# Kernel optimization log

Measured on AMD Instinct MI355X. Metric: run time of the kernel, lower is better.

The kernel has to match this reference:

```python
"""Two-layer hybrid streaming-encoder trunk with parallel head groups per layer.

Each layer: pre-RMSNorm -> ONE combined input projection whose columns are split
into a chunked-band relative-bias attention group (8 heads x 64, QK-norm) and a
chunked gMLP spatial-gating group (8 channel groups x 64) -> per-group output
RMSNorm -> concatenation -> ONE output projection -> residual; then pre-RMSNorm
SwiGLU FFN -> residual. All mixing is chunk-causal with CHUNK = 64 frames.

Inputs:  x (BATCH, SEQ, D_MODEL) float32 plus per-layer parameters stacked on a
         leading DEPTH axis.
Output:  (BATCH, SEQ, D_MODEL)
"""
import jax, jax.numpy as jnp
from jax import lax

D_MODEL = 1024
BATCH = 8
SEQ = 2048
DEPTH = 2

CHUNK = 64
MIX_WIDTH = D_MODEL
ATT_HEADS = 8
HEAD_DIM = 64
ATT_WIDTH = ATT_HEADS * HEAD_DIM
LEFT_CHUNKS = 8
BAND = (LEFT_CHUNKS + 1) * CHUNK
MAX_REL = 2 * CHUNK
GMLP_WIDTH = MIX_WIDTH - ATT_WIDTH
GMLP_GROUPS = 8
GMLP_GROUP_DIM = GMLP_WIDTH // GMLP_GROUPS
GMLP_BLOCK = 128
D_FF = ((8 * D_MODEL // 3 + 255) // 256) * 256
IN_WIDTH = 3 * ATT_WIDTH + 2 * GMLP_WIDTH
EPS = 1e-6
NEG_INF = -1e30


def rmsnorm(x, g):
    x32 = x.astype(jnp.float32)
    y = x32 * lax.rsqrt(jnp.mean(x32 * x32, axis=-1, keepdims=True) + EPS)
    return (y * g.astype(jnp.float32)).astype(x.dtype)


def band_attention(q, k, v, q_g, k_g, rel_table):
    """Chunked attention: each chunk of CHUNK queries attends to its own chunk and
    the LEFT_CHUNKS previous chunks. q,k,v: (B, S, ATT_WIDTH). rel_table: (H, 2*MAX_REL+1)."""
    B, S, _ = q.shape
    nc = S // CHUNK
    shp = (B, nc, CHUNK, ATT_HEADS, HEAD_DIM)
    q = rmsnorm(q.reshape(shp), q_g)
    k = rmsnorm(k.reshape(shp), k_g)
    v = v.reshape(shp)
    pad = ((0, 0), (LEFT_CHUNKS, 0), (0, 0), (0, 0), (0, 0))
    kp = jnp.pad(k, pad)
    vp = jnp.pad(v, pad)
    k_band = jnp.concatenate([kp[:, j:j + nc] for j in range(LEFT_CHUNKS + 1)], axis=2)
    v_band = jnp.concatenate([vp[:, j:j + nc] for j in range(LEFT_CHUNKS + 1)], axis=2)
    scores = jnp.einsum('bnqhd,bnkhd->bhnqk', q, k_band).astype(jnp.float32) * (HEAD_DIM ** -0.5)
    q_pos = LEFT_CHUNKS * CHUNK + jnp.arange(CHUNK)[:, None]
    k_pos = jnp.arange(BAND)[None, :]
    rel_idx = jnp.clip(q_pos - k_pos, -MAX_REL, MAX_REL) + MAX_REL
    bias = rel_table[:, rel_idx].astype(jnp.float32)
    scores = scores + bias[None, :, None, :, :]
    key_chunk = jnp.arange(nc)[:, None] - LEFT_CHUNKS + (jnp.arange(BAND) // CHUNK)[None, :]
    valid = key_chunk >= 0
    scores = jnp.where(valid[None, None, :, None, :], scores, NEG_INF)
    p = jax.nn.softmax(scores, axis=-1).astype(v.dtype)
    out = jnp.einsum('bhnqk,bnkhd->bnqhd', p, v_band)
    return out.reshape(B, S, ATT_WIDTH)


def spatial_gating(u, vg, norm_g, w_s, b_s):
    """gMLP spatial gating unit over blocks of GMLP_BLOCK positions, per channel group.
    u, vg: (B, S, GMLP_WIDTH); w_s: (G, T, T); b_s: (G, T)."""
    B, S, _ = u.shape
    nb = S // GMLP_BLOCK
    u = jax.nn.gelu(u)
    vg = rmsnorm(jax.nn.gelu(vg), norm_g)
    vg = vg.reshape(B, nb, GMLP_BLOCK, GMLP_GROUPS, GMLP_GROUP_DIM)
    t = jnp.arange(GMLP_BLOCK)
    mask = (t[:, None] // CHUNK) >= (t[None, :] // CHUNK)
    w = jnp.where(mask[None], w_s, jnp.zeros_like(w_s))
    mixed = jnp.einsum('gts,bnsgc->bntgc', w, vg) + b_s.T[None, None, :, :, None]
    return u * mixed.reshape(B, S, GMLP_WIDTH)


def setup_inputs(seed: int = 0) -> dict:
    key = jax.random.key(seed)
    ks = jax.random.split(key, 16)
    f32 = jnp.float32
    nrm = lambda k, shp, s: jax.random.normal(k, shp, f32) * s
    return {
        "x": nrm(ks[0], (BATCH, SEQ, D_MODEL), 1.0),
        "mix_norm_g": 1.0 + nrm(ks[1], (DEPTH, D_MODEL), 0.02),
        "w_in": nrm(ks[2], (DEPTH, D_MODEL, IN_WIDTH), D_MODEL ** -0.5),
        "q_norm_g": 1.0 + nrm(ks[3], (DEPTH, HEAD_DIM), 0.02),
        "k_norm_g": 1.0 + nrm(ks[4], (DEPTH, HEAD_DIM), 0.02),
        "rel_bias": nrm(ks[5], (DEPTH, ATT_HEADS, 2 * MAX_REL + 1), 0.1),
        "sgu_norm_g": 1.0 + nrm(ks[6], (DEPTH, GMLP_WIDTH), 0.02),
        "w_spatial": nrm(ks[7], (DEPTH, GMLP_GROUPS, GMLP_BLOCK, GMLP_BLOCK), 0.5 * GMLP_BLOCK ** -0.5),
        "b_spatial": 1.0 + nrm(ks[8], (DEPTH, GMLP_GROUPS, GMLP_BLOCK), 0.01),
        "att_out_norm_g": 1.0 + nrm(ks[9], (DEPTH, ATT_WIDTH), 0.02),
        "gmlp_out_norm_g": 1.0 + nrm(ks[10], (DEPTH, GMLP_WIDTH), 0.02),
        "w_out": nrm(ks[11], (DEPTH, MIX_WIDTH, D_MODEL), MIX_WIDTH ** -0.5),
        "ffn_norm_g": 1.0 + nrm(ks[12], (DEPTH, D_MODEL), 0.02),
        "w_ffn_in": nrm(ks[13], (DEPTH, D_MODEL, 2 * D_FF), D_MODEL ** -0.5),
        "w_ffn_out": nrm(ks[14], (DEPTH, D_FF, D_MODEL), D_FF ** -0.5),
    }


def reference(x, mix_norm_g, w_in, q_norm_g, k_norm_g, rel_bias, sgu_norm_g, w_spatial,
              b_spatial, att_out_norm_g, gmlp_out_norm_g, w_out, ffn_norm_g, w_ffn_in,
              w_ffn_out):
    split_pts = [ATT_WIDTH, 2 * ATT_WIDTH, 3 * ATT_WIDTH, 3 * ATT_WIDTH + GMLP_WIDTH]
    for l in range(DEPTH):
        h = rmsnorm(x, mix_norm_g[l])
        proj = jnp.einsum('bsd,de->bse', h, w_in[l])
        q, k, v, u, vg = jnp.split(proj, split_pts, axis=-1)
        a = band_attention(q, k, v, q_norm_g[l], k_norm_g[l], rel_bias[l])
        g = spatial_gating(u, vg, sgu_norm_g[l], w_spatial[l], b_spatial[l])
        mix = jnp.concatenate([rmsnorm(a, att_out_norm_g[l]),
                               rmsnorm(g, gmlp_out_norm_g[l])], axis=-1)
        x = x + jnp.einsum('bse,ed->bsd', mix, w_out[l])
        h = rmsnorm(x, ffn_norm_g[l])
        gate, up = jnp.split(jnp.einsum('bsd,df->bsf', h, w_ffn_in[l]), 2, axis=-1)
        x = x + jnp.einsum('bsf,fd->bsd', jax.nn.silu(gate) * up, w_ffn_out[l])
    return x
```

## Files before the change

### kernel.hip

```cpp
#include <hip/hip_runtime.h>
#include <hip/hip_cooperative_groups.h>
#include <cstdio>
#include <cstdint>
namespace cg = cooperative_groups;
namespace pg8 {
#define PG8_LAS __attribute__((address_space(3)))
typedef unsigned short bf16_t;
typedef short bf16x8 __attribute__((ext_vector_type(8)));
typedef float f32x4 __attribute__((ext_vector_type(4)));
typedef unsigned u32x4 __attribute__((ext_vector_type(4)));
constexpr int BM = 256, BK = 64, HALF = 128, HTB = HALF * BK * 2  , STAGE_BYTES = 8 * HTB, NXCD = 8, WGM = 8;

__host__ __device__ __forceinline__ int lds_byte(int r, int c) { const int st = (r >> 4) * 2 + (c >> 5), rr = r & 15, cc = c & 31, ob = rr * 64 + cc * 2; return st * 1024 + (ob ^ (((ob >> 9) & 1) << 5)); }
__host__ __device__ __forceinline__ void stage_rc(int b, int& R, int& C) { const int st = b / 1024, sb = b % 1024, swz = sb ^ (((sb >> 9) & 1) << 5); R = (st >> 1) * 16 + swz / 64; C = (st & 1) * 32 + (swz % 64) / 2; }
__host__ __device__ __forceinline__ int perm32(int rho) { const int n = rho >> 4, i = rho & 15; return 8 * (i >> 2) + 4 * n + (i & 3); }

struct Unit { int pm, pn; };
struct Gemm { const bf16_t* A; const bf16_t* Bt; int M, N, K; };

struct StaticOrder {
    int nM, nN, nwg, G, c;
    __host__ __device__ void init(int M, int N, int G_, int c_) { nM = M / BM; nN = N / BM; nwg = nM * nN; G = G_; c = c_; }
    __host__ __device__ bool next(int i, Unit& u) const {
        const long L = (long)i * G + c; if (L >= nwg) return false;
// ... 132 lines not shown
            }
    }
};
template <class Epi, class Sched, bool ALIGN_EPI = false, bool SP2 = false>
__device__ __forceinline__ void gemm_phase(PG8_LAS unsigned char* lds, const Gemm g, const Sched& S, const Epi& E) {
    int tid_l = threadIdx.x; asm volatile("" : "+v"(tid_l));
    const int tid = tid_l, wid = __builtin_amdgcn_readfirstlane(tid >> 6), lane = tid & 63, wr = wid >> 2, wc = wid & 3, fr = lane & 15, fq = lane >> 4;
    const int K = g.K, nt = K / BK;
    unsigned voffA[2], voffB[2];
#pragma unroll
    for (int i = 0; i < 2; ++i) { int R, C; stage_rc(tid * 16 + i * 8192, R, C); const int Rb = Epi::PERM ? ((R & ~31) + perm32(R & 31)) : R;
        voffA[i] = (unsigned)(R * K + C) * 2u; voffB[i] = (unsigned)(Rb * K + C) * 2u; }
    const size_t kstep = (size_t)(BK * 2);
    const size_t hstep = (size_t)HALF * K * 2;
    const size_t tstep = 2 * hstep;
    const unsigned ldsw = (unsigned)wid * 1024u;
    const int aoff = lds_byte(wr * 64 + fr, fq * 8), boff = lds_byte(wc * 32 + fr, fq * 8);
#define PG8_SA(b, h) (((b) * 2 + (h)) * HTB)
#define PG8_SB(b, h) ((4 + (b) * 2 + (h)) * HTB)
#define PG8_STAGE(bufoff, gbase, voff) do { _Pragma("unroll") for (int _i = 0; _i < 2; ++_i) \
        __builtin_amdgcn_global_load_lds((const unsigned*)((const char*)(gbase) + (voff)[_i]), (PG8_LAS unsigned*)(lds + (bufoff) + ldsw + _i * 8192), 16, 0, 0); } while (0)
#define PG8_LDA(dst, b, h) do { _Pragma("unroll") for (int m = 0; m < 4; ++m) _Pragma("unroll") for (int k = 0; k < 2; ++k) dst[m][k] = *(const PG8_LAS bf16x8*)(lds + PG8_SA(b, h) + aoff + m * 2048 + k * 1024); } while (0)
#define PG8_LDB(dst, b, h) do { _Pragma("unroll") for (int n = 0; n < 2; ++n) _Pragma("unroll") for (int k = 0; k < 2; ++k) dst[n][k] = *(const PG8_LAS bf16x8*)(lds + PG8_SB(b, h) + boff + n * 2048 + k * 1024); } while (0)
#define PG8_MMA(ai, bj, At, Bt) do { __builtin_amdgcn_s_setprio(1); _Pragma("unroll") for (int m = 0; m < 4; ++m) _Pragma("unroll") for (int n = 0; n < 2; ++n) _Pragma("unroll") for (int k = 0; k < 2; ++k) \
        acc[ai][bj][m][n] = __builtin_amdgcn_mfma_f32_16x16x32_bf16(Bt[n][k], At[m][k], acc[ai][bj][m][n], 0, 0, 0); __builtin_amdgcn_s_setprio(0); } while (0)
#define PG8_WAIT_V(n) asm volatile("s_waitcnt vmcnt(" #n ")" ::: "memory")
#define PG8_WAIT_L(n) asm volatile("s_waitcnt lgkmcnt(" #n ")" ::: "memory")
#define PG8_BAR __builtin_amdgcn_s_barrier()
#define PG8_SCHED __builtin_amdgcn_sched_barrier(0)
    Unit cur, nxt; int ui = 0;
    if (!S.next(0, cur)) return;
    f32x4 acc[2][2][4][2];
#pragma unroll
    for (int a = 0; a < 2; ++a)
#pragma unroll
        for (int b = 0; b < 2; ++b)
#pragma unroll
            for (int m = 0; m < 4; ++m)
#pragma unroll
                for (int n = 0; n < 2; ++n) acc[a][b][m][n] = (f32x4){0.f, 0.f, 0.f, 0.f};
    bf16x8 At[4][2], B0[2][2], B1[2][2];
    const char* cA = (const char*)g.A + (size_t)cur.pm * tstep; const char* cB = (const char*)g.Bt + (size_t)cur.pn * tstep;
    S.a_ready(cur);
    if constexpr (SP2) {
        PG8_STAGE(PG8_SB(0, 0), cB, voffB); PG8_STAGE(PG8_SB(0, 1), cB + hstep, voffB); PG8_STAGE(PG8_SA(0, 0), cA, voffA); PG8_STAGE(PG8_SA(0, 1), cA + hstep, voffA);
        if (wr == 1) PG8_BAR;
        PG8_WAIT_V(2); PG8_BAR;
        PG8_STAGE(PG8_SB(1, 0), cB + kstep, voffB); PG8_STAGE(PG8_SA(1, 0), cA + kstep, voffA); PG8_STAGE(PG8_SB(1, 1), cB + hstep + kstep, voffB);
        PG8_WAIT_V(6); PG8_BAR;
    } else {
        PG8_STAGE(PG8_SB(0, 0), cB, voffB); PG8_STAGE(PG8_SA(0, 0), cA, voffA); PG8_STAGE(PG8_SB(0, 1), cB + hstep, voffB); PG8_STAGE(PG8_SA(0, 1), cA + hstep, voffA);
        if (wr == 1) PG8_BAR;
        PG8_WAIT_V(4); PG8_BAR;
        PG8_STAGE(PG8_SB(1, 0), cB + kstep, voffB); PG8_STAGE(PG8_SA(1, 0), cA + kstep, voffA); PG8_STAGE(PG8_SB(1, 1), cB + hstep + kstep, voffB);
        PG8_WAIT_V(6); PG8_BAR;
    }
    for (;;) {
        const bool has_next = S.next(ui + 1, nxt);
        const char* nA = has_next ? (const char*)g.A + (size_t)nxt.pm * tstep : cA; const char* nB = has_next ? (const char*)g.Bt + (size_t)nxt.pn * tstep : cB;
        for (int t = 0; t < nt; t += 2) {
            const bool last = (t == nt - 2);
            const char* a1 = cA + (size_t)(t + 1) * kstep;
            const char* a2 = last ? nA : cA + (size_t)(t + 2) * kstep; const char* b2 = last ? nB : cB + (size_t)(t + 2) * kstep;
            const char* a3 = a2 + kstep; const char* b3 = b2 + kstep;
            if (last && has_next) S.a_ready(nxt);
            if constexpr (SP2) {
            PG8_LDB(B0, 0, 0); PG8_LDB(B1, 0, 1); PG8_SCHED; PG8_LDA(At, 0, 0); PG8_STAGE(PG8_SA(1, 1), a1 + hstep, voffA);
            PG8_WAIT_V(8); PG8_WAIT_L(0); PG8_BAR; PG8_MMA(0, 0, At, B0); PG8_MMA(0, 1, At, B1); PG8_BAR; PG8_SCHED;
            PG8_LDA(At, 0, 1); PG8_STAGE(PG8_SB(0, 0), b2, voffB); PG8_STAGE(PG8_SB(0, 1), b2 + hstep, voffB); PG8_STAGE(PG8_SA(0, 0), a2, voffA);
            PG8_WAIT_V(8); PG8_WAIT_L(0); PG8_BAR; PG8_MMA(1, 0, At, B0); PG8_MMA(1, 1, At, B1); PG8_BAR; PG8_SCHED;
            PG8_LDB(B0, 1, 0); PG8_LDB(B1, 1, 1); PG8_SCHED; PG8_LDA(At, 1, 0); PG8_STAGE(PG8_SA(0, 1), a2 + hstep, voffA);
            PG8_WAIT_V(8); PG8_WAIT_L(0); PG8_BAR; PG8_MMA(0, 0, At, B0); PG8_MMA(0, 1, At, B1); PG8_BAR; PG8_SCHED;
            PG8_LDA(At, 1, 1); PG8_STAGE(PG8_SB(1, 0), b3, voffB); PG8_STAGE(PG8_SB(1, 1), b3 + hstep, voffB); PG8_STAGE(PG8_SA(1, 0), a3, voffA);
            PG8_WAIT_V(8); PG8_WAIT_L(0); PG8_BAR; PG8_MMA(1, 0, At, B0); PG8_MMA(1, 1, At, B1); PG8_BAR; PG8_SCHED;
            } else {
            PG8_LDB(B0, 0, 0); PG8_SCHED; PG8_LDA(At, 0, 0); PG8_STAGE(PG8_SA(1, 1), a1 + hstep, voffA);
            PG8_WAIT_L(8); PG8_BAR; PG8_WAIT_L(0); PG8_MMA(0, 0, At, B0); PG8_BAR; PG8_SCHED;
            PG8_LDB(B1, 0, 1); PG8_STAGE(PG8_SB(0, 0), b2, voffB);
            PG8_BAR; PG8_WAIT_L(0); PG8_MMA(0, 1, At, B1); PG8_BAR;
            PG8_LDA(At, 0, 1); PG8_STAGE(PG8_SA(0, 0), a2, voffA);
            PG8_BAR; PG8_WAIT_L(0); PG8_MMA(1, 0, At, B0); PG8_BAR; PG8_SCHED;
            PG8_STAGE(PG8_SB(0, 1), b2 + hstep, voffB);
            PG8_WAIT_V(6); PG8_BAR; PG8_MMA(1, 1, At, B1); PG8_BAR;
            PG8_LDB(B0, 1, 0); PG8_SCHED; PG8_LDA(At, 1, 0); PG8_STAGE(PG8_SA(0, 1), a2 + hstep, voffA);
            PG8_WAIT_L(8); PG8_BAR; PG8_WAIT_L(0); PG8_MMA(0, 0, At, B0); PG8_BAR; PG8_SCHED;
            PG8_LDB(B1, 1, 1); PG8_STAGE(PG8_SB(1, 0), b3, voffB);
            PG8_BAR; PG8_WAIT_L(0); PG8_MMA(0, 1, At, B1); PG8_BAR;
            PG8_LDA(At, 1, 1); PG8_STAGE(PG8_SA(1, 0), a3, voffA);
            PG8_BAR; PG8_WAIT_L(0); PG8_MMA(1, 0, At, B0); PG8_BAR; PG8_SCHED;
            PG8_STAGE(PG8_SB(1, 1), b3 + hstep, voffB);
            PG8_WAIT_V(6); PG8_BAR; PG8_MMA(1, 1, At, B1); PG8_BAR;
            }
        }
        if constexpr (ALIGN_EPI) { if (wr == 0) PG8_BAR; }
        if constexpr (!Epi::AFTER_DRAIN) { E(acc, cur, wr, wc, fr, fq); S.done(cur); }
        if (!has_next) break;
#pragma unroll
        for (int a = 0; a < 2; ++a)
#pragma unroll
            for (int b = 0; b < 2; ++b)
#pragma unroll
                for (int m = 0; m < 4; ++m)
#pragma unroll
                    for (int n = 0; n < 2; ++n) acc[a][b][m][n] = (f32x4){0.f, 0.f, 0.f, 0.f};
        cur = nxt; cA = nA; cB = nB; ++ui;
        if constexpr (ALIGN_EPI) { if (wr == 1) PG8_BAR; }
    }
    PG8_WAIT_V(0);
    if constexpr (!ALIGN_EPI) { if (wr == 0) PG8_BAR; }
    PG8_BAR;
    if constexpr (Epi::AFTER_DRAIN) { E.fused(acc, cur, wr, wc, fr, fq, lds, wid, lane); S.done(cur); }
#undef PG8_SA
#undef PG8_SB
#undef PG8_STAGE
#undef PG8_LDA
#undef PG8_LDB
#undef PG8_MMA
#undef PG8_WAIT_V
#undef PG8_WAIT_L
#undef PG8_BAR
#undef PG8_SCHED
}
}
constexpr int NB = 8, SEQ = 2048, DM = 1024, M = NB * SEQ, NIN = 2560, DFF = 2816, NFF2 = 2 * DFF, DEPTH = 2;
constexpr int NWAVES = 8;
constexpr size_t MiB = 1u << 20;
constexpr size_t WS_ROWSS = 1 * MiB;
constexpr size_t WS_VGSS = 2 * MiB;
constexpr size_t WS_WSP = 3 * MiB;
constexpr size_t WS_W0 = 4 * MiB, WS_WSTRIDE = 24 * MiB;
constexpr size_t WOFF_IN = 0, WOFF_OUT = 5 * MiB, WOFF_FIN = 7 * MiB, WOFF_FOUT = 18 * MiB;
constexpr size_t WS_XB = 52 * MiB;
constexpr size_t WS_PROJ = 84 * MiB;
constexpr size_t WS_MIX = 164 * MiB;
constexpr size_t WS_HID = 84 * MiB;
constexpr size_t WS_END = 196 * MiB;
constexpr int LDS_BYTES = 147456;

#define GAS __attribute__((address_space(1)))
#define LAS __attribute__((address_space(3)))
typedef unsigned short bf16;
typedef unsigned v4u __attribute__((ext_vector_type(4)));
typedef float f32x4 __attribute__((ext_vector_type(4)));
__device__ __forceinline__ unsigned f2bf(float f) { unsigned u = __builtin_bit_cast(unsigned, f); return (u + 0x7fffu + ((u >> 16) & 1u)) >> 16; }
__device__ __forceinline__ unsigned pk2(float lo, float hi) { return f2bf(lo) | (f2bf(hi) << 16); }
__device__ __forceinline__ float bf2f(bf16 v) { return __builtin_bit_cast(float, (unsigned)v << 16); }
__device__ __forceinline__ float wave_sum(float v) {
#pragma unroll
    for (int o = 1; o < 64; o <<= 1) v += __shfl_xor(v, o);
    return v;
}
#define LDS_WAIT() asm volatile("s_waitcnt lgkmcnt(0)" ::: "memory")

__device__ __forceinline__ void p0_transpose_item(const float* W, int K, int N, bf16* WT, int k0, int n0, int prow0, const float* gk, LAS float* scr, int lane) {
#pragma unroll 8
    for (int i = 0; i < 32; ++i) { const int kk = 2 * i + (lane >> 5); float w = W[(size_t)(k0 + kk) * N + n0 + (lane & 31)]; if (gk) w *= gk[k0 + kk]; scr[kk * 33 + (lane & 31)] = w; }
    LDS_WAIT(); asm volatile("" ::: "memory");
    const int c = lane & 7;
#pragma unroll
    for (int j = 0; j < 4; ++j) { const int n = (lane >> 3) + 8 * j; const LAS float* s = scr + (8 * c) * 33 + n;
        v4u o; o.x = pk2(s[0 * 33], s[1 * 33]); o.y = pk2(s[2 * 33], s[3 * 33]); o.z = pk2(s[4 * 33], s[5 * 33]); o.w = pk2(s[6 * 33], s[7 * 33]);
        *(v4u*)(WT + (size_t)(prow0 + n) * K + k0 + 8 * c) = o; }
    LDS_WAIT(); asm volatile("" ::: "memory");
}
__host__ __device__ __forceinline__ int map_in(int n) { const int T = n >> 8, nn = n & 255; return 256 * T + 128 * ((nn >> 5) & 1) + 32 * (nn >> 6) + (nn & 31); }
__host__ __device__ __forceinline__ int map_fin(int n) { return n < DFF ? 256 * (n >> 7) + (n & 127) : 256 * ((n - DFF) >> 7) + 128 + ((n - DFF) & 127); }

typedef GAS unsigned gu32;
#define RLX_AGENT __ATOMIC_RELAXED, __HIP_MEMORY_SCOPE_AGENT
constexpr int MISC_OFF = LDS_BYTES - 64;
constexpr size_t WS_BAR = 0;
constexpr size_t BAR_ZERO_BYTES = 16384;
#define XB_TMO      128
#define XB_XCNT(j)  (256  + 64 * (j))
#define XB_XSUB(j)  (1280 + 64 * (j))
#define XB_XGEN(j)  (2304 + 64 * (j))
#define XB_TOP      3328
#define XB_TOPGEN   3392
#define XCD_BAR_WORDS 3456
#define XB_SPIN_CAP (1u << 18)

__device__ __forceinline__ unsigned xb_ld(unsigned* p)              { return __hip_atomic_load(p, __ATOMIC_RELAXED, __HIP_MEMORY_SCOPE_AGENT); }
__device__ __forceinline__ unsigned xb_add(unsigned* p, unsigned v) { return __hip_atomic_fetch_add(p, v, __ATOMIC_RELAXED, __HIP_MEMORY_SCOPE_AGENT); }
__device__ __forceinline__ unsigned xb_xcc_id() { return (unsigned)__builtin_amdgcn_s_getreg((3 << 11) | 20) & 0xFu; }
#define XB_SPIN(cond, bar) do { unsigned _sp = 0; while (cond) { __builtin_amdgcn_s_sleep(1); \
    if ((++_sp & 255u) == 0u) { if (xb_ld(&(bar)[XB_TMO])) break; if (_sp > XB_SPIN_CAP) { atomicAdd(&(bar)[XB_TMO], 1u); break; } } } } while (0)

struct XcdBarrier {
    unsigned* bar; unsigned x;
    volatile LAS unsigned* st;
};

__device__ __forceinline__ XcdBarrier xcd_barrier_post(unsigned* bar, volatile LAS unsigned* st) {
    XcdBarrier b; b.bar = bar; b.x = xb_xcc_id(); b.st = st;
    if (threadIdx.x == 0) (void)xb_add(&bar[XB_XCNT(b.x)], 1u);
    return b;
}
__device__ __forceinline__ void xcd_barrier_complete(unsigned* bar, unsigned x, unsigned& nloc, unsigned& nx) {
    const unsigned G = gridDim.x * gridDim.y * gridDim.z;
    unsigned sum, cnt, mine, sp = 0u;
    for (;;) {
        sum = 0u; cnt = 0u; mine = 0u;
#pragma unroll
        for (unsigned j = 0; j < 16; ++j) { const unsigned c = xb_ld(&bar[XB_XCNT(j)]); sum += c; cnt += (c > 0u) ? 1u : 0u; mine = (j == x) ? c : mine; }
        if (sum == G) break;
        __builtin_amdgcn_s_sleep(1);
        if ((++sp & 255u) == 0u) { if (xb_ld(&bar[XB_TMO])) break; if (sp > XB_SPIN_CAP) { atomicAdd(&bar[XB_TMO], 1u); break; } }
    }
    nloc = mine > 0u ? mine : 1u; nx = cnt > 0u ? cnt : 1u;
}

__device__ __forceinline__ void xcd_barrier(const XcdBarrier& b) {
    asm volatile("s_waitcnt vmcnt(0)" ::: "memory");
    __syncthreads();
    if (threadIdx.x == 0) {
        unsigned* bar = b.bar;
        __builtin_amdgcn_s_waitcnt(0);
        unsigned nloc = b.st[0], nx = b.st[1];
        if (nloc == 0u) { xcd_barrier_complete(bar, b.x, nloc, nx); b.st[0] = nloc; b.st[1] = nx; }
        const unsigned old = xb_add(&bar[XB_XSUB(b.x)], 1u);
        const unsigned gen = old / nloc;
        if (old + 1u == (gen + 1u) * nloc) {
            __builtin_amdgcn_fence(__ATOMIC_RELEASE, "agent");
            asm volatile("s_waitcnt vmcnt(0)" ::: "memory");
            const unsigned og = xb_add(&bar[XB_TOP], 1u);
            const unsigned tg = og / nx;
            if (og + 1u == (tg + 1u) * nx) xb_add(&bar[XB_TOPGEN], 1u);
            else XB_SPIN(xb_ld(&bar[XB_TOPGEN]) == tg, bar);
            __builtin_amdgcn_fence(__ATOMIC_ACQUIRE, "agent");
            xb_add(&bar[XB_XGEN(b.x)], 1u);
            asm volatile("s_waitcnt vmcnt(0)" ::: "memory");
        } else {
            XB_SPIN(xb_ld(&bar[XB_XGEN(b.x)]) == gen, bar);
            __builtin_amdgcn_fence(__ATOMIC_ACQUIRE, "agent");
            asm volatile("s_waitcnt vmcnt(0)" ::: "memory");
        }
    }
    __syncthreads();
}

#define GRID_BAR() do { XcdBarrier bar_; bar_.bar = (unsigned*)(kargs_ws() + WS_BAR); bar_.x = xb_xcc_id(); bar_.st = (volatile LAS unsigned*)(lds + MISC_OFF); xcd_barrier(bar_); } while (0)
struct Args { const float* in[15]; float* out; unsigned char* ws; };
typedef const __attribute__((address_space(4))) Args CArgs;
__device__ __forceinline__ CArgs* kargs();
__device__ __forceinline__ unsigned char* kargs_ws();
__device__ __forceinline__ CArgs* kargs() { CArgs* p = (CArgs*)__builtin_amdgcn_kernarg_segment_ptr(); asm volatile("" : "+s"(p)); return p; }
__device__ __forceinline__ unsigned char* kargs_ws() { return kargs()->ws; }

__device__ __forceinline__ void prologue(CArgs* a, LAS unsigned char* lds, int wave, int lane) {
    LAS float* scr = (LAS float*)(lds + wave * 16384);
    const int gw = blockIdx.x * NWAVES + wave, NGW = gridDim.x * NWAVES;
    constexpr int I_IN = (DM / 64) * (NIN / 32), I_OUT = (DM / 64) * (DM / 32), I_FIN = (DM / 64) * (NFF2 / 32), I_FOUT = (DFF / 64) * (DM / 32);
    constexpr int I_LAYER = I_IN + I_OUT + I_FIN + I_FOUT;
    for (int it = gw; it < DEPTH * I_LAYER; it += NGW) {
        const int l = it / I_LAYER; int r = it % I_LAYER;
        unsigned char* wb = a->ws + WS_W0 + (size_t)l * WS_WSTRIDE;
        if (r < I_IN) { const int nblk = NIN / 32, kb = r / nblk, nb = r % nblk;
            p0_transpose_item(a->in[2] + (size_t)l * DM * NIN, DM, NIN, (bf16*)(wb + WOFF_IN), 64 * kb, 32 * nb, map_in(32 * nb), a->in[1] + l * DM, scr, lane); continue; } r -= I_IN;
        if (r < I_OUT) { const int nblk = DM / 32, kb = r / nblk, nb = r % nblk;
            p0_transpose_item(a->in[11] + (size_t)l * DM * DM, DM, DM, (bf16*)(wb + WOFF_OUT), 64 * kb, 32 * nb, 32 * nb, nullptr, scr, lane); continue; } r -= I_OUT;
        if (r < I_FIN) { const int nblk = NFF2 / 32, kb = r / nblk, nb = r % nblk;
            p0_transpose_item(a->in[13] + (size_t)l * DM * NFF2, DM, NFF2, (bf16*)(wb + WOFF_FIN), 64 * kb, 32 * nb, map_fin(32 * nb), a->in[12] + l * DM, scr, lane); continue; } r -= I_FIN;
        { const int nblk = DM / 32, kb = r / nblk, nb = r % nblk;
            p0_transpose_item(a->in[14] + (size_t)l * DFF * DM, DFF, DM, (bf16*)(wb + WOFF_FOUT), 64 * kb, 32 * nb, 32 * nb, nullptr, scr, lane); }
    }
    float* rowss = (float*)(a->ws + WS_ROWSS); bf16* xb = (bf16*)(a->ws + WS_XB);
    for (int m = gw; m < M; m += NGW) {
        const f32x4* xr = (const f32x4*)(a->in[0] + (size_t)m * DM) + lane; f32x4* orow = (f32x4*)(a->out + (size_t)m * DM) + lane;
        unsigned long long* o8 = (unsigned long long*)(xb + (size_t)m * DM) + lane;
        float s = 0.f;
#pragma unroll
        for (int j = 0; j < 4; ++j) { const f32x4 v = xr[64 * j]; s += (v.x * v.x + v.y * v.y) + (v.z * v.z + v.w * v.w); orow[64 * j] = v;
            o8[64 * j] = (unsigned long long)pk2(v.x, v.y) | ((unsigned long long)pk2(v.z, v.w) << 32); }
        s = wave_sum(s);
        if (lane < 16) rowss[(size_t)m * 16 + lane] = lane == 0 ? s : 0.f;
    }
    { const float* wsp = a->in[7]; bf16* o = (bf16*)(a->ws + WS_WSP); const int gt = blockIdx.x * 512 + threadIdx.x, NT = gridDim.x * 512;
      for (int i = gt; i < DEPTH * 8 * 128 * 128; i += NT) { const int s = i & 127, t = (i >> 7) & 127; o[i] = (bf16)(((t >> 6) >= (s >> 6)) ? f2bf(wsp[i]) : 0u); } }
}

__device__ __forceinline__ void mixer_naive(CArgs* a, int l, LAS unsigned char* lds, int wave, int lane) {
    const bf16* P = (const bf16*)(a->ws + WS_PROJ); bf16* MIX = (bf16*)(a->ws + WS_MIX);
    const float* vgss = (const float*)(a->ws + WS_VGSS); const bf16* wsp = (const bf16*)(a->ws + WS_WSP) + (size_t)l * 8 * 128 * 128;
    const float* rel = a->in[5] + (size_t)l * 8 * 257; const float* sgu_g = a->in[6] + l * 512; const float* bsp = a->in[8] + l * 8 * 128;
    const float* ag = a->in[9] + l * 512; const float* gg = a->in[10] + l * 512;
    LAS float* red = (LAS float*)lds;
    for (int tok = blockIdx.x; tok < M; tok += gridDim.x) {
        const int b = tok / SEQ, t = tok % SEQ, c = t >> 6;
        const int h = wave;
        const float q = bf2f(P[(size_t)tok * NIN + h * 64 + lane]);
        float mx = -INFINITY, lsum = 0.f, o = 0.f;
        const int k0 = (c >= 8 ? c - 8 : 0) * 64, k1 = c * 64 + 63;
        for (int kt = k0; kt <= k1; ++kt) {
            const size_t kr = (size_t)(b * SEQ + kt) * NIN;
            float s = wave_sum(q * bf2f(P[kr + 512 + h * 64 + lane]));
            int d = t - kt; d = d < -128 ? -128 : (d > 128 ? 128 : d);
            s += rel[h * 257 + d + 128] * pg8::LOG2E;
            const float mn = fmaxf(mx, s), al = __builtin_amdgcn_exp2f(mx - mn), p = __builtin_amdgcn_exp2f(s - mn);
            lsum = lsum * al + p; o = o * al + p * bf2f(P[kr + 1024 + h * 64 + lane]); mx = mn;
        }
        o = o / lsum;
        const int g = wave, nb = t >> 7, tp = t & 127, ns = tp < 64 ? 64 : 128;
        float mixd = 0.f;
        for (int s = 0; s < ns; ++s) {
            const int srow = b * SEQ + nb * 128 + s;
            const f32x4* pv = (const f32x4*)(vgss + (size_t)srow * 8); const f32x4 p0 = pv[0], p1 = pv[1];
            const float rs = __builtin_amdgcn_rsqf((((p0[0] + p0[1]) + (p0[2] + p0[3])) + ((p1[0] + p1[1]) + (p1[2] + p1[3]))) * (1.0f / 512.0f) + pg8::RMS_EPS);
            mixd += bf2f(wsp[(g * 128 + tp) * 128 + s]) * (bf2f(P[(size_t)srow * NIN + 2048 + g * 64 + lane]) * rs * sgu_g[g * 64 + lane]);
        }
        const float gv = bf2f(P[(size_t)tok * NIN + 1536 + g * 64 + lane]) * (mixd + bsp[g * 128 + tp]);
        const float so = wave_sum(o * o), sg = wave_sum(gv * gv);
        __syncthreads();
        if (lane == 0) { red[wave] = so; red[8 + wave] = sg; }
        __syncthreads();
        float ta = 0.f, tg = 0.f;
#pragma unroll
        for (int w = 0; w < 8; ++w) { ta += red[w]; tg += red[8 + w]; }
        const float ra = __builtin_amdgcn_rsqf(ta * (1.0f / 512.0f) + pg8::RMS_EPS), rg = __builtin_amdgcn_rsqf(tg * (1.0f / 512.0f) + pg8::RMS_EPS);
        MIX[(size_t)tok * DM + h * 64 + lane] = (bf16)f2bf(o * ra * ag[h * 64 + lane]);
        MIX[(size_t)tok * DM + 512 + g * 64 + lane] = (bf16)f2bf(gv * rg * gg[g * 64 + lane]);
    }
    __syncthreads();
}

#ifndef FAST_MIXER
#define FAST_MIXER 1
#endif
#ifndef PHM
#define PHM 31
#endif
#ifndef REPM
#define REPM 0
#endif
#define REPEAT(bit) for (int rep_ = 0; rep_ < (((REPM) >> (bit)) & 1) + 1; ++rep_)
namespace mx {
typedef float f32x16 __attribute__((ext_vector_type(16)));
typedef short bf16x8 __attribute__((ext_vector_type(8)));
typedef short s16x4 __attribute__((ext_vector_type(4)));
typedef unsigned u32x2 __attribute__((ext_vector_type(2)));
constexpr int TBL_OFF = 131072;
constexpr int RED_OFF = TBL_OFF + 8 * 260 * 4;
__device__ __forceinline__ int crow(int r, int hi) { return (r & 3) + 8 * (r >> 2) + 4 * hi; }
__device__ __forceinline__ int vimg(int row, int chunk) { return row * 128 + ((chunk * 16) ^ (((row >> 1) & 1) << 6)); }
__device__ __forceinline__ s16x4 tr64(LAS unsigned char* p) { return __builtin_bit_cast(s16x4, __builtin_amdgcn_ds_read_tr16_b64_v4i16((LAS s16x4*)p)); }
__device__ __forceinline__ bf16x8 cat8(s16x4 a, s16x4 b) { return (bf16x8){a[0], a[1], a[2], a[3], b[0], b[1], b[2], b[3]}; }
__device__ __forceinline__ unsigned cvtpk(float lo, float hi) { unsigned r; asm("v_cvt_pk_bf16_f32 %0, %1, %2" : "=v"(r) : "v"(lo), "v"(hi)); return r; }
#define MX_FENCE() asm volatile("" ::: "memory")

__device__ __forceinline__ void attn_task(const bf16* P, int b, int c, int half, int h, LAS unsigned char* wl, const LAS float* tbl, int lane, f32x16 (&o)[2]) {
    const int r32 = lane & 31, hi = lane >> 5;
    const size_t tok0 = (size_t)b * SEQ + c * 64 + half * 32;
    bf16x8 qf[4];
#pragma unroll
    for (int d0 = 0; d0 < 4; ++d0) qf[d0] = *(const bf16x8*)(P + (tok0 + r32) * NIN + h * 64 + d0 * 16 + hi * 8);
#pragma unroll
    for (int r = 0; r < 16; ++r) { o[0][r] = 0.f; o[1][r] = 0.f; }
    float m = -INFINITY, l = 0.f;
    const int kc0 = c >= 8 ? c - 8 : 0;
    const int dhalf = (lane >> 4) & 1, qq = (lane & 15) >> 2, p4 = lane & 3;
    int vb[2];
#pragma unroll
    for (int dt = 0; dt < 2; ++dt) vb[dt] = (4 * hi + qq) * 128 + ((64 * dt + 32 * dhalf + 8 * p4) ^ ((qq >> 1) << 6));
    const int prow = lane >> 3, pch = lane & 7;
    bf16x8 kf[2][4];
    const unsigned koff = (unsigned)(r32 * NIN + hi * 8) * 2u, voff = (unsigned)(prow * NIN + (pch ^ (((lane >> 4) & 1) << 2)) * 8) * 2u;
#define MX_LOADK(kc) do { const char* kp_ = (const char*)(P + ((size_t)b * SEQ + (kc) * 64) * NIN + 512 + h * 64); \
        _Pragma("unroll") for (int kt = 0; kt < 2; ++kt) _Pragma("unroll") for (int d0 = 0; d0 < 4; ++d0) kf[kt][d0] = *(const bf16x8*)(kp_ + (size_t)(kt * 32 * NIN + d0 * 16) * 2 + koff); } while (0)
#define MX_LOADV(kc, bufo) do { const char* vp_ = (const char*)(P + ((size_t)b * SEQ + (kc) * 64) * NIN + 1024 + h * 64); \
        _Pragma("unroll") for (int i = 0; i < 8; ++i) __builtin_amdgcn_global_load_lds((const unsigned*)(vp_ + (size_t)(i * 8 * NIN) * 2 + voff), (LAS unsigned*)(wl + (bufo) + i * 1024), 16, 0, 0); } while (0)
    MX_LOADK(kc0); MX_LOADV(kc0, 0);
    int buf = 0;
    for (int kc = kc0; kc <= c; ++kc) {
        const int j = kc - c + 8;
        LAS unsigned char* vt = wl + buf * 8192;
        asm volatile("s_waitcnt vmcnt(0)" ::: "memory");
        if (kc < c) MX_LOADV(kc + 1, (buf ^ 1) * 8192);
        f32x16 st[2];
        if (j <= 5) { const float bc = tbl[256];
#pragma unroll
            for (int r = 0; r < 16; ++r) { st[0][r] = bc; st[1][r] = bc; } }
        else { int D0 = 64 * (8 - j) + half * 32 + r32 - 4 * hi; asm volatile("" : "+v"(D0));
#pragma unroll
            for (int kt = 0; kt < 2; ++kt)
#pragma unroll
                for (int r = 0; r < 16; ++r) { int idx = D0 - (32 * kt + (r & 3) + 8 * (r >> 2)); idx = idx < -128 ? -128 : (idx > 128 ? 128 : idx); st[kt][r] = tbl[idx + 128]; } }
#pragma unroll
        for (int kt = 0; kt < 2; ++kt)
#pragma unroll
            for (int d0 = 0; d0 < 4; ++d0) st[kt] = __builtin_amdgcn_mfma_f32_32x32x16_bf16(kf[kt][d0], qf[d0], st[kt], 0, 0, 0);
        if (kc < c) { MX_LOADK(kc + 1); }
        float mxv = fmaxf(st[0][0], st[1][0]);
#pragma unroll
        for (int r = 1; r < 16; ++r) mxv = fmaxf(mxv, fmaxf(st[0][r], st[1][r]));
        mxv = fmaxf(mxv, __shfl_xor(mxv, 32));
        const float mn = fmaxf(m, mxv), al = __builtin_amdgcn_exp2f(m - mn); m = mn;
        float rs = 0.f;
#pragma unroll
        for (int kt = 0; kt < 2; ++kt)
#pragma unroll
            for (int r = 0; r < 16; ++r) { const float p = __builtin_amdgcn_exp2f(st[kt][r] - mn); st[kt][r] = p; rs += p; }
        l = l * al + rs;
#pragma unroll
        for (int r = 0; r < 16; ++r) { o[0][r] *= al; o[1][r] *= al; }
        bf16x8 pf[4];
#pragma unroll
        for (int s = 0; s < 4; ++s) { v4u w; const int kt = s >> 1, r0 = 8 * (s & 1);
            w.x = cvtpk(st[kt][r0 + 0], st[kt][r0 + 1]); w.y = cvtpk(st[kt][r0 + 2], st[kt][r0 + 3]); w.z = cvtpk(st[kt][r0 + 4], st[kt][r0 + 5]); w.w = cvtpk(st[kt][r0 + 6], st[kt][r0 + 7]);
            pf[s] = __builtin_bit_cast(bf16x8, w); }
#pragma unroll
        for (int dt = 0; dt < 2; ++dt)
#pragma unroll
            for (int s = 0; s < 4; ++s) { const s16x4 a0 = tr64(vt + vb[dt] + (16 * s) * 128), a1 = tr64(vt + vb[dt] + (16 * s + 8) * 128);
                o[dt] = __builtin_amdgcn_mfma_f32_32x32x16_bf16(cat8(a0, a1), pf[s], o[dt], 0, 0, 0); }
        MX_FENCE();
        buf ^= 1;
    }
#undef MX_LOADK
#undef MX_LOADV
    l += __shfl_xor(l, 32);
    const float inv = 1.0f / l;
#pragma unroll
    for (int r = 0; r < 16; ++r) { o[0][r] *= inv; o[1][r] *= inv; }
}

__device__ __forceinline__ void sgu_task(const bf16* P, const float* vgss, const bf16* wsp_l, const float* sgu_g, const float* bsp_l, int b, int c, int half, int g, LAS unsigned char* wl, int lane, f32x16 (&o)[2]) {
    const int r32 = lane & 31, hi = lane >> 5;
    const int nb = c >> 1, cb = c & 1, tpos0 = cb * 64 + half * 32, ns = cb ? 128 : 64;
    const size_t srow0 = (size_t)b * SEQ + nb * 128, tok0 = (size_t)b * SEQ + c * 64 + half * 32;
    const int prow = lane >> 3, pch = lane & 7;
    const f32x4 g0 = *(const f32x4*)(sgu_g + g * 64 + pch * 8), g1 = *(const f32x4*)(sgu_g + g * 64 + pch * 8 + 4);
    MX_FENCE();
#pragma unroll 4
    for (int i = 0; i < ns / 8; ++i) {
        const int row = prow + 8 * i; const size_t srow = srow0 + row;
        const f32x4 p0 = *(const f32x4*)(vgss + srow * 8), p1 = *(const f32x4*)(vgss + srow * 8 + 4);
        const float rs = __builtin_amdgcn_rsqf((((p0[0] + p0[1]) + (p0[2] + p0[3])) + ((p1[0] + p1[1]) + (p1[2] + p1[3]))) * (1.0f / 512.0f) + pg8::RMS_EPS);
        const v4u raw = *(const v4u*)(P + srow * NIN + 2048 + g * 64 + pch * 8);
        v4u w;
        w.x = cvtpk(__builtin_bit_cast(float, raw.x << 16) * rs * g0[0], __builtin_bit_cast(float, raw.x & 0xffff0000u) * rs * g0[1]);
        w.y = cvtpk(__builtin_bit_cast(float, raw.y << 16) * rs * g0[2], __builtin_bit_cast(float, raw.y & 0xffff0000u) * rs * g0[3]);
        w.z = cvtpk(__builtin_bit_cast(float, raw.z << 16) * rs * g1[0], __builtin_bit_cast(float, raw.z & 0xffff0000u) * rs * g1[1]);
        w.w = cvtpk(__builtin_bit_cast(float, raw.w << 16) * rs * g1[2], __builtin_bit_cast(float, raw.w & 0xffff0000u) * rs * g1[3]);
        *(LAS v4u*)(wl + vimg(row, pch)) = w;
    }
    MX_FENCE();
#pragma unroll
    for (int r = 0; r < 16; ++r) { o[0][r] = 0.f; o[1][r] = 0.f; }
    const int dhalf = (lane >> 4) & 1, qq = (lane & 15) >> 2, p4 = lane & 3;
    int vbs[2];
#pragma unroll
    for (int ct = 0; ct < 2; ++ct) vbs[ct] = (8 * hi + qq) * 128 + ((64 * ct + 32 * dhalf + 8 * p4) ^ ((qq >> 1) << 6));
    const bf16* wrow = wsp_l + ((size_t)g * 128 + tpos0 + r32) * 128 + hi * 8;
#pragma unroll 4
    for (int step = 0; step < ns / 16; ++step) {
        const bf16x8 wf = *(const bf16x8*)(wrow + 16 * step);
#pragma unroll
        for (int ct = 0; ct < 2; ++ct) { const s16x4 a0 = tr64(wl + vbs[ct] + (16 * step) * 128), a1 = tr64(wl + vbs[ct] + (16 * step + 4) * 128);
            o[ct] = __builtin_amdgcn_mfma_f32_32x32x16_bf16(cat8(a0, a1), wf, o[ct], 0, 0, 0); }
    }
    MX_FENCE();
    const float bt = bsp_l[g * 128 + tpos0 + r32];
    const bf16* up = P + (tok0 + r32) * NIN + 1536 + g * 64 + 4 * hi;
#pragma unroll
    for (int ct = 0; ct < 2; ++ct)
#pragma unroll
        for (int rg = 0; rg < 4; ++rg) { const u32x2 uu = *(const u32x2*)(up + 32 * ct + 8 * rg);
            o[ct][4 * rg + 0] = __builtin_bit_cast(float, uu.x << 16) * (o[ct][4 * rg + 0] + bt); o[ct][4 * rg + 1] = __builtin_bit_cast(float, uu.x & 0xffff0000u) * (o[ct][4 * rg + 1] + bt);
            o[ct][4 * rg + 2] = __builtin_bit_cast(float, uu.y << 16) * (o[ct][4 * rg + 2] + bt); o[ct][4 * rg + 3] = __builtin_bit_cast(float, uu.y & 0xffff0000u) * (o[ct][4 * rg + 3] + bt); }
}

__device__ __forceinline__ void norm_store(const f32x16 (&o)[2], LAS float* red, int wave, int lane, const float* gain, bf16* dst) {
    const int r32 = lane & 31, hi = lane >> 5;
    float ss = 0.f;
#pragma unroll
    for (int r = 0; r < 16; ++r) ss += o[0][r] * o[0][r] + o[1][r] * o[1][r];
    ss += __shfl_xor(ss, 32);
    if (hi == 0) red[wave * 32 + r32] = ss;
    __syncthreads();
    float tot = 0.f;
#pragma unroll
    for (int w = 0; w < 8; ++w) tot += red[w * 32 + r32];
    const float rn = __builtin_amdgcn_rsqf(tot * (1.0f / 512.0f) + pg8::RMS_EPS);
#pragma unroll
    for (int ct = 0; ct < 2; ++ct)
#pragma unroll
        for (int rg = 0; rg < 4; ++rg) { const int ch = 32 * ct + 8 * rg + 4 * hi; const f32x4 gv = *(const f32x4*)(gain + ch);
            u32x2 w; w.x = cvtpk(o[ct][4 * rg + 0] * rn * gv[0], o[ct][4 * rg + 1] * rn * gv[1]); w.y = cvtpk(o[ct][4 * rg + 2] * rn * gv[2], o[ct][4 * rg + 3] * rn * gv[3]);
            *(u32x2*)(dst + (size_t)r32 * DM + ch) = w; }
}

__device__ __forceinline__ void mixer_fast(CArgs* a, int l, LAS unsigned char* lds, int wave, int lane) {
    const bf16* P = (const bf16*)(a->ws + WS_PROJ); bf16* MIX = (bf16*)(a->ws + WS_MIX);
    const float* vgss = (const float*)(a->ws + WS_VGSS); const bf16* wsp_l = (const bf16*)(a->ws + WS_WSP) + (size_t)l * 8 * 128 * 128;
    const float* rel = a->in[5] + (size_t)l * 8 * 257; const float* sgu_g = a->in[6] + l * 512; const float* bsp_l = a->in[8] + l * 8 * 128;
    const float* ag = a->in[9] + l * 512; const float* gg = a->in[10] + l * 512;
    LAS float* tbl = (LAS float*)(lds + TBL_OFF); LAS float* red = (LAS float*)(lds + RED_OFF);
    for (int i = threadIdx.x; i < 8 * 257; i += NWAVES * 64) { const int h = i / 257, k = i % 257; tbl[h * 260 + k] = rel[i] * pg8::LOG2E; }
    __syncthreads();
    LAS unsigned char* wl = lds + wave * 16384;
    for (int u = blockIdx.x; u < NB * (SEQ / 64); u += gridDim.x) {
        const int b = u & 7, c = u >> 3;
#pragma nounroll
        for (int half = 0; half < 2; ++half) {
            const size_t tok0 = (size_t)b * SEQ + c * 64 + half * 32;
            f32x16 o[2];
            attn_task(P, b, c, half, wave, wl, tbl + wave * 260, lane, o);
            norm_store(o, red, wave, lane, ag + wave * 64, MIX + tok0 * DM + wave * 64);
            sgu_task(P, vgss, wsp_l, sgu_g, bsp_l, b, c, half, wave, wl, lane, o);
            norm_store(o, red + 256, wave, lane, gg + wave * 64, MIX + tok0 * DM + 512 + wave * 64);
        }
    }
    __syncthreads();
}
}

__global__ void __launch_bounds__(NWAVES * 64, 2) fwd_megakernel(Args a_unused) {
    extern __shared__ __attribute__((aligned(16))) unsigned char lds_raw[];
    LAS unsigned char* lds = (LAS unsigned char*)lds_raw;
    if (threadIdx.x < 16) ((LAS unsigned*)(lds + MISC_OFF))[threadIdx.x] = 0u;
    __syncthreads();
    (void)xcd_barrier_post((unsigned*)(kargs_ws() + WS_BAR), (volatile LAS unsigned*)(lds + MISC_OFF));
    { const int tid = threadIdx.x, lane = tid & 63, wave = __builtin_amdgcn_readfirstlane(tid >> 6);
      REPEAT(0) prologue(kargs(), lds, wave, lane); }
    GRID_BAR();
#if (REPM >> 6) & 1
    for (int i_ = 0; i_ < 10; ++i_) GRID_BAR();
#endif
#pragma nounroll
    for (int l = 0; l < DEPTH; ++l) {
#if PHM & 1
        REPEAT(1) {
            CArgs* a = kargs(); unsigned char* ws = a->ws; unsigned char* wb = ws + WS_W0 + (size_t)l * WS_WSTRIDE;
            pg8::Gemm g{(const bf16*)(ws + WS_XB), (const bf16*)(wb + WOFF_IN), M, NIN, DM}; pg8::StaticOrder S; S.init(M, NIN, (int)gridDim.x, (int)blockIdx.x);
            pg8::EpiInProj E{(bf16*)(ws + WS_PROJ), (const float*)(ws + WS_ROWSS), (float*)(ws + WS_VGSS), a->in[3] + l * 64, a->in[4] + l * 64};
            pg8::gemm_phase<pg8::EpiInProj, pg8::StaticOrder, true, true>(lds, g, S, E);
        }
#endif
        GRID_BAR();
#if PHM & 2
        REPEAT(2) { int tid = threadIdx.x; asm volatile("" : "+v"(tid)); const int lane = tid & 63, wave = __builtin_amdgcn_readfirstlane(tid >> 6);
#if FAST_MIXER
          mx::mixer_fast(kargs(), l, lds, wave, lane);
#else
          mixer_naive(kargs(), l, lds, wave, lane);
#endif
        }
#endif
        GRID_BAR();
#if PHM & 4
        REPEAT(3) {
            CArgs* a = kargs(); unsigned char* ws = a->ws; unsigned char* wb = ws + WS_W0 + (size_t)l * WS_WSTRIDE; float* xo = a->out;
            float* xw = (((REPM >> 3) & 1) && rep_ == 0) ? (float*)(ws + 84 * MiB) : xo;
            pg8::Gemm g{(const bf16*)(ws + WS_MIX), (const bf16*)(wb + WOFF_OUT), M, DM, DM}; pg8::StaticOrder S; S.init(M, DM, (int)gridDim.x, (int)blockIdx.x);
            pg8::EpiResid E{xo, xw, (bf16*)(ws + WS_XB), (float*)(ws + WS_ROWSS)};
            pg8::gemm_phase<pg8::EpiResid, pg8::StaticOrder, true, true>(lds, g, S, E);
        }
#endif
        GRID_BAR();
#if PHM & 8
        REPEAT(4) {
            CArgs* a = kargs(); unsigned char* ws = a->ws; unsigned char* wb = ws + WS_W0 + (size_t)l * WS_WSTRIDE;
            pg8::Gemm g{(const bf16*)(ws + WS_XB), (const bf16*)(wb + WOFF_FIN), M, NFF2, DM}; pg8::StaticOrder S; S.init(M, NFF2, (int)gridDim.x, (int)blockIdx.x);
            pg8::EpiSwiGLU E{(bf16*)(ws + WS_HID), (const float*)(ws + WS_ROWSS)};
            pg8::gemm_phase<pg8::EpiSwiGLU, pg8::StaticOrder, true, true>(lds, g, S, E);
        }
#endif
        GRID_BAR();
#if PHM & 16
        REPEAT(5) {
            CArgs* a = kargs(); unsigned char* ws = a->ws; unsigned char* wb = ws + WS_W0 + (size_t)l * WS_WSTRIDE; float* xo = a->out;
            float* xw = (((REPM >> 5) & 1) && rep_ == 0) ? (float*)(ws + 192 * MiB) : xo;
            pg8::Gemm g{(const bf16*)(ws + WS_HID), (const bf16*)(wb + WOFF_FOUT), M, DM, DFF}; pg8::StaticOrder S; S.init(M, DM, (int)gridDim.x, (int)blockIdx.x);
            pg8::EpiResid E{xo, xw, (bf16*)(ws + WS_XB), (float*)(ws + WS_ROWSS)};
            pg8::gemm_phase<pg8::EpiResid, pg8::StaticOrder, true, true>(lds, g, S, E);
        }
#endif
        if (l + 1 < DEPTH) GRID_BAR();
    }
}

extern "C" void kernel_launch(void* const* d_in, const int* in_sizes, int n_in, void* d_out, int out_size, void* d_ws, size_t ws_size, hipStream_t stream) {
    static int grid = 0;
    if (grid == 0) {
        if (n_in != 15 || in_sizes[0] != M * DM || out_size != M * DM || ws_size < WS_END) { fprintf(stderr, "kernel_launch: unexpected shapes (n_in %d, ws %zu)\n", n_in, ws_size); grid = -1; return; }
        int dev = 0, cus = 0, per_cu = 0;
        hipGetDevice(&dev); hipDeviceGetAttribute(&cus, hipDeviceAttributeMultiprocessorCount, dev);
        if (hipFuncSetAttribute((const void*)fwd_megakernel, hipFuncAttributeMaxDynamicSharedMemorySize, LDS_BYTES) != hipSuccess) { fprintf(stderr, "kernel_launch: hipFuncSetAttribute failed\n"); grid = -1; return; }
        if (hipOccupancyMaxActiveBlocksPerMultiprocessor(&per_cu, (const void*)fwd_megakernel, NWAVES * 64, LDS_BYTES) != hipSuccess || per_cu < 1) { fprintf(stderr, "kernel_launch: occupancy query failed (%d)\n", per_cu); (void)hipGetLastError(); per_cu = 1; }
        grid = cus * (per_cu > 1 ? 1 : per_cu);
    }
    if (grid < 0) return;
    if (hipMemsetAsync((char*)d_ws + WS_BAR, 0, BAR_ZERO_BYTES, stream) != hipSuccess) { fprintf(stderr, "kernel_launch: hipMemsetAsync failed\n"); return; }
    Args a{};
    for (int i = 0; i < 15; ++i) a.in[i] = (const float*)d_in[i];
    a.out = (float*)d_out; a.ws = (unsigned char*)d_ws;
    void* args[] = {&a};
    hipError_t e = hipLaunchCooperativeKernel((const void*)fwd_megakernel, dim3(grid), dim3(NWAVES * 64), args, LDS_BYTES, stream);
    if (e != hipSuccess) fprintf(stderr, "cooperative launch failed: %s (grid %d)\n", hipGetErrorString(e), grid);
}
```

Baseline: 1.214 ms.

## Transpose weights in 64x64 tiles with ds_read_tr and drop x copy to output

The prologue weight-transpose now handles 64x64 tiles per wave. It uses vectorized float4 global loads, packs to bf16 before writing to LDS with an XOR swizzle, and reads back with the ds_read_tr16_b64 transpose instruction, which means fewer, wider memory operations. The prologue also no longer copies x into the output buffer. Instead, the first layer's residual epilogue reads x directly from the input. This relies on EpiResid's residual source pointer being distinct from the write target and on the LDS transpose layout being correct.

```diff
diff --git a/kernel.hip b/kernel.hip
--- a/kernel.hip
+++ b/kernel.hip
@@ -308,15 +308,27 @@
 }
 #define LDS_WAIT() asm volatile("s_waitcnt lgkmcnt(0)" ::: "memory")
 
-__device__ __forceinline__ void p0_transpose_item(const float* W, int K, int N, bf16* WT, int k0, int n0, int prow0, const float* gk, LAS float* scr, int lane) {
-#pragma unroll 8
-    for (int i = 0; i < 32; ++i) { const int kk = 2 * i + (lane >> 5); float w = W[(size_t)(k0 + kk) * N + n0 + (lane & 31)]; if (gk) w *= gk[k0 + kk]; scr[kk * 33 + (lane & 31)] = w; }
-    LDS_WAIT(); asm volatile("" ::: "memory");
-    const int c = lane & 7;
-#pragma unroll
-    for (int j = 0; j < 4; ++j) { const int n = (lane >> 3) + 8 * j; const LAS float* s = scr + (8 * c) * 33 + n;
-        v4u o; o.x = pk2(s[0 * 33], s[1 * 33]); o.y = pk2(s[2 * 33], s[3 * 33]); o.z = pk2(s[4 * 33], s[5 * 33]); o.w = pk2(s[6 * 33], s[7 * 33]);
-        *(v4u*)(WT + (size_t)(prow0 + n) * K + k0 + 8 * c) = o; }
+typedef short tp_s16x4 __attribute__((ext_vector_type(4)));
+__device__ __forceinline__ void p0_transpose_item(const float* W, int K, int N, bf16* WT, int k0, int n0, int prow0, int prow1, const float* gk, LAS unsigned char* scr, int lane) {
+    const int lr = lane >> 4, n4 = (lane & 15) * 4;
+    f32x4 v[16];
+#pragma unroll
+    for (int i = 0; i < 16; ++i) v[i] = *(const f32x4*)(W + (size_t)(k0 + 4 * i + lr) * N + n0 + n4);
+#pragma unroll
+    for (int i = 0; i < 16; ++i) { const int k = 4 * i + lr; const float gg = gk ? gk[k0 + k] : 1.f;
+        unsigned long long w = (unsigned long long)pk2(v[i].x * gg, v[i].y * gg) | ((unsigned long long)pk2(v[i].z * gg, v[i].w * gg) << 32);
+        *(LAS unsigned long long*)(scr + k * 128 + ((n4 * 2) ^ (((k >> 1) & 1) << 6))) = w; }
+    asm volatile("" ::: "memory");
+    const int hh = lane >> 5, g2 = (lane >> 4) & 1, i16 = lane & 15, qq = i16 >> 2, p4 = i16 & 3;
+#pragma unroll
+    for (int j = 0; j < 8; ++j) { const int c = 2 * (j >> 1) + hh, nb = 32 * (j & 1) + 16 * g2;
+        const int a0 = (8 * c + qq) * 128 + (((nb + 4 * p4) * 2) ^ ((qq >> 1) << 6));
+        const tp_s16x4 lo = __builtin_bit_cast(tp_s16x4, __builtin_amdgcn_ds_read_tr16_b64_v4i16((LAS tp_s16x4*)(scr + a0)));
+        const tp_s16x4 hi4 = __builtin_bit_cast(tp_s16x4, __builtin_amdgcn_ds_read_tr16_b64_v4i16((LAS tp_s16x4*)(scr + a0 + 4 * 128)));
+        typedef short s16x8_t __attribute__((ext_vector_type(8)));
+        const s16x8_t o = (s16x8_t){lo[0], lo[1], lo[2], lo[3], hi4[0], hi4[1], hi4[2], hi4[3]};
+        const int prow = ((j & 1) ? prow1 : prow0) + 16 * g2 + i16;
+        *(s16x8_t*)(WT + (size_t)prow * K + k0 + 8 * c) = o; }
     LDS_WAIT(); asm volatile("" ::: "memory");
 }
 __host__ __device__ __forceinline__ int map_in(int n) { const int T = n >> 8, nn = n & 255; return 256 * T + 128 * ((nn >> 5) & 1) + 32 * (nn >> 6) + (nn & 31); }
@@ -404,29 +416,29 @@
 __device__ __forceinline__ unsigned char* kargs_ws() { return kargs()->ws; }
 
 __device__ __forceinline__ void prologue(CArgs* a, LAS unsigned char* lds, int wave, int lane) {
-    LAS float* scr = (LAS float*)(lds + wave * 16384);
+    LAS unsigned char* scr = lds + wave * 16384;
     const int gw = blockIdx.x * NWAVES + wave, NGW = gridDim.x * NWAVES;
-    constexpr int I_IN = (DM / 64) * (NIN / 32), I_OUT = (DM / 64) * (DM / 32), I_FIN = (DM / 64) * (NFF2 / 32), I_FOUT = (DFF / 64) * (DM / 32);
+    constexpr int I_IN = (DM / 64) * (NIN / 64), I_OUT = (DM / 64) * (DM / 64), I_FIN = (DM / 64) * (NFF2 / 64), I_FOUT = (DFF / 64) * (DM / 64);
     constexpr int I_LAYER = I_IN + I_OUT + I_FIN + I_FOUT;
     for (int it = gw; it < DEPTH * I_LAYER; it += NGW) {
         const int l = it / I_LAYER; int r = it % I_LAYER;
         unsigned char* wb = a->ws + WS_W0 + (size_t)l * WS_WSTRIDE;
-        if (r < I_IN) { const int nblk = NIN / 32, kb = r / nblk, nb = r % nblk;
-            p0_transpose_item(a->in[2] + (size_t)l * DM * NIN, DM, NIN, (bf16*)(wb + WOFF_IN), 64 * kb, 32 * nb, map_in(32 * nb), a->in[1] + l * DM, scr, lane); continue; } r -= I_IN;
-        if (r < I_OUT) { const int nblk = DM / 32, kb = r / nblk, nb = r % nblk;
-            p0_transpose_item(a->in[11] + (size_t)l * DM * DM, DM, DM, (bf16*)(wb + WOFF_OUT), 64 * kb, 32 * nb, 32 * nb, nullptr, scr, lane); continue; } r -= I_OUT;
-        if (r < I_FIN) { const int nblk = NFF2 / 32, kb = r / nblk, nb = r % nblk;
-            p0_transpose_item(a->in[13] + (size_t)l * DM * NFF2, DM, NFF2, (bf16*)(wb + WOFF_FIN), 64 * kb, 32 * nb, map_fin(32 * nb), a->in[12] + l * DM, scr, lane); continue; } r -= I_FIN;
-        { const int nblk = DM / 32, kb = r / nblk, nb = r % nblk;
-            p0_transpose_item(a->in[14] + (size_t)l * DFF * DM, DFF, DM, (bf16*)(wb + WOFF_FOUT), 64 * kb, 32 * nb, 32 * nb, nullptr, scr, lane); }
+        if (r < I_IN) { const int nblk = NIN / 64, kb = r / nblk, nb = r % nblk;
+            p0_transpose_item(a->in[2] + (size_t)l * DM * NIN, DM, NIN, (bf16*)(wb + WOFF_IN), 64 * kb, 64 * nb, map_in(64 * nb), map_in(64 * nb + 32), a->in[1] + l * DM, scr, lane); continue; } r -= I_IN;
+        if (r < I_OUT) { const int nblk = DM / 64, kb = r / nblk, nb = r % nblk;
+            p0_transpose_item(a->in[11] + (size_t)l * DM * DM, DM, DM, (bf16*)(wb + WOFF_OUT), 64 * kb, 64 * nb, 64 * nb, 64 * nb + 32, nullptr, scr, lane); continue; } r -= I_OUT;
+        if (r < I_FIN) { const int nblk = NFF2 / 64, kb = r / nblk, nb = r % nblk;
+            p0_transpose_item(a->in[13] + (size_t)l * DM * NFF2, DM, NFF2, (bf16*)(wb + WOFF_FIN), 64 * kb, 64 * nb, map_fin(64 * nb), map_fin(64 * nb + 32), a->in[12] + l * DM, scr, lane); continue; } r -= I_FIN;
+        { const int nblk = DM / 64, kb = r / nblk, nb = r % nblk;
+            p0_transpose_item(a->in[14] + (size_t)l * DFF * DM, DFF, DM, (bf16*)(wb + WOFF_FOUT), 64 * kb, 64 * nb, 64 * nb, 64 * nb + 32, nullptr, scr, lane); }
     }
     float* rowss = (float*)(a->ws + WS_ROWSS); bf16* xb = (bf16*)(a->ws + WS_XB);
     for (int m = gw; m < M; m += NGW) {
-        const f32x4* xr = (const f32x4*)(a->in[0] + (size_t)m * DM) + lane; f32x4* orow = (f32x4*)(a->out + (size_t)m * DM) + lane;
+        const f32x4* xr = (const f32x4*)(a->in[0] + (size_t)m * DM) + lane;
         unsigned long long* o8 = (unsigned long long*)(xb + (size_t)m * DM) + lane;
         float s = 0.f;
 #pragma unroll
-        for (int j = 0; j < 4; ++j) { const f32x4 v = xr[64 * j]; s += (v.x * v.x + v.y * v.y) + (v.z * v.z + v.w * v.w); orow[64 * j] = v;
+        for (int j = 0; j < 4; ++j) { const f32x4 v = xr[64 * j]; s += (v.x * v.x + v.y * v.y) + (v.z * v.z + v.w * v.w);
             o8[64 * j] = (unsigned long long)pk2(v.x, v.y) | ((unsigned long long)pk2(v.z, v.w) << 32); }
         s = wave_sum(s);
         if (lane < 16) rowss[(size_t)m * 16 + lane] = lane == 0 ? s : 0.f;
@@ -708,7 +720,7 @@
             CArgs* a = kargs(); unsigned char* ws = a->ws; unsigned char* wb = ws + WS_W0 + (size_t)l * WS_WSTRIDE; float* xo = a->out;
             float* xw = (((REPM >> 3) & 1) && rep_ == 0) ? (float*)(ws + 84 * MiB) : xo;
             pg8::Gemm g{(const bf16*)(ws + WS_MIX), (const bf16*)(wb + WOFF_OUT), M, DM, DM}; pg8::StaticOrder S; S.init(M, DM, (int)gridDim.x, (int)blockIdx.x);
-            pg8::EpiResid E{xo, xw, (bf16*)(ws + WS_XB), (float*)(ws + WS_ROWSS)};
+            pg8::EpiResid E{l == 0 ? a->in[0] : (const float*)xo, xw, (bf16*)(ws + WS_XB), (float*)(ws + WS_ROWSS)};
             pg8::gemm_phase<pg8::EpiResid, pg8::StaticOrder, true, true>(lds, g, S, E);
         }
 #endif
```

Result: faster. 1.140 ms (-6.1%).
